# Performance work log

Hardware: AMD Instinct MI355X
Metric: run time of the kernel (lower is better)

## Reference

```python
"""One layer of a conditioned hybrid bidirectional encoder with parallel head groups, applied to two request groups that share the same parameters.

Inputs:
  x_prompt (BATCH, SEQ, D_MODEL), x_sample (DEC_BATCH, DEC_SEQ, D_MODEL)
  c_prompt (BATCH, D_MODEL), c_sample (DEC_BATCH, D_MODEL): per-sequence conditioning vectors
  per-layer weights are stacked with a leading DEPTH axis; rel_bias and g_final are shared.
Outputs: (y_prompt (BATCH, SEQ, D_MODEL), y_sample (DEC_BATCH, DEC_SEQ, D_MODEL)).

Layer: adaLN-modulated RMSNorm -> one combined input projection split into
  group A: windowed GQA (|q-k| <= 128) with learned per-head sink logit and T5 relative bias, in banded blocks
  group B: multi-head latent attention (compressed KV latent + decoupled rotary key), dense, swept over query blocks
-> concatenated head-group outputs -> one output projection -> gated residual;
then adaLN-modulated RMSNorm -> squared-ReLU MLP -> gated residual. Final RMSNorm.
"""
import math
import jax, jax.numpy as jnp
from jax import lax
import numpy as np

D_MODEL = 2048
BATCH = 8
SEQ = 2048
DEPTH = 1
DEC_BATCH = 1
DEC_SEQ = 16384

HEAD_DIM = 128
A_HEADS = 8
A_KV_HEADS = 2
A_GROUP = A_HEADS // A_KV_HEADS
WINDOW = 128
BLOCK = 128
N_BUCKETS = 32
MAX_DISTANCE = 128
B_HEADS = 8
KV_RANK = 512
QK_NOPE = 128
QK_ROPE = 64
V_DIM = 128
ROPE_THETA = 10000.0
D_FF = 4 * D_MODEL
EPS = 1e-6
NEG = -1e30

A_Q = A_HEADS * HEAD_DIM
A_KV = A_KV_HEADS * HEAD_DIM
B_QN = B_HEADS * QK_NOPE
B_QR = B_HEADS * QK_ROPE
D_IN = A_Q + 2 * A_KV + B_QN + B_QR + KV_RANK + QK_ROPE
D_MIX_OUT = A_HEADS * HEAD_DIM + B_HEADS * V_DIM


def rmsnorm(x, g):
    xf = x.astype(jnp.float32)
    y = xf * lax.rsqrt(jnp.mean(xf * xf, axis=-1, keepdims=True) + EPS)
    return (y * g.astype(jnp.float32)).astype(x.dtype)


def t5_bucket(rel):
    half = N_BUCKETS // 2
    max_exact = half // 2
    ret = jnp.where(rel > 0, half, 0)
    n = jnp.abs(rel)
    nf = jnp.maximum(n, 1).astype(jnp.float32)
    large = max_exact + (jnp.log(nf / max_exact) / math.log(MAX_DISTANCE / max_exact)
                         * (half - max_exact)).astype(jnp.int32)
    large = jnp.minimum(large, half - 1)
    return ret + jnp.where(n < max_exact, n, large)


def rope(x, pos):
    half = QK_ROPE // 2
    inv = ROPE_THETA ** (-jnp.arange(half, dtype=jnp.float32) / half)
    ang = pos.astype(jnp.float32)[:, None] * inv[None, :]
    cos = jnp.cos(ang)[:, None, :]
    sin = jnp.sin(ang)[:, None, :]
    xf = x.astype(jnp.float32)
    x1, x2 = xf[..., :half], xf[..., half:]
    return jnp.concatenate([x1 * cos - x2 * sin, x1 * sin + x2 * cos], axis=-1).astype(x.dtype)


def window_attention(q, k, v, sink, rel_bias):
    B, S = q.shape[0], q.shape[1]
    nb = S // BLOCK
    qb = q.reshape(B, nb, BLOCK, A_KV_HEADS, A_GROUP, HEAD_DIM)
    pad = ((0, 0), (BLOCK, BLOCK), (0, 0), (0, 0))
    kp = jnp.pad(k, pad).reshape(B, nb + 2, BLOCK, A_KV_HEADS, HEAD_DIM)
    vp = jnp.pad(v, pad).reshape(B, nb + 2, BLOCK, A_KV_HEADS, HEAD_DIM)
    kb = jnp.concatenate([kp[:, :-2], kp[:, 1:-1], kp[:, 2:]], axis=2)
    vb = jnp.concatenate([vp[:, :-2], vp[:, 1:-1], vp[:, 2:]], axis=2)
    s = jnp.einsum('bnqgrd,bnkgd->bngrqk', qb, kb,
                   preferred_element_type=jnp.float32) * (HEAD_DIM ** -0.5)
    q_off = jnp.arange(BLOCK)[:, None]
    k_off = jnp.arange(3 * BLOCK)[None, :] - BLOCK
    rel = k_off - q_off
    bias = rel_bias.astype(jnp.float32)[t5_bucket(rel)]
    bias = bias.transpose(2, 0, 1).reshape(A_KV_HEADS, A_GROUP, BLOCK, 3 * BLOCK)
    k_abs = jnp.arange(nb)[:, None] * BLOCK + k_off
    valid = (jnp.abs(rel) <= WINDOW)[None] & ((k_abs >= 0) & (k_abs < S))[:, None, :]
    s = jnp.where(valid[None, :, None, None], s + bias, NEG)
    sink_l = sink.astype(jnp.float32).reshape(A_KV_HEADS, A_GROUP)[None, None, :, :, None, None]
    m = jnp.maximum(jnp.max(s, axis=-1, keepdims=True), sink_l)
    p = jnp.exp(s - m)
    denom = jnp.sum(p, axis=-1, keepdims=True) + jnp.exp(sink_l - m)
    p = (p / denom).astype(v.dtype)
    o = jnp.einsum('bngrqk,bnkgd->bnqgrd', p, vb)
    return o.reshape(B, S, A_HEADS * HEAD_DIM)


def latent_attention(q_nope, q_rope, c_kv, k_rope, g_kv, w_kv_b):
    B, S = q_nope.shape[0], q_nope.shape[1]
    pos = jnp.arange(S)
    qr = rope(q_rope.reshape(B, S, B_HEADS, QK_ROPE), pos)
    kr = rope(k_rope[:, :, None, :], pos)[:, :, 0]
    kv = (rmsnorm(c_kv, g_kv) @ w_kv_b).reshape(B, S, B_HEADS, QK_NOPE + V_DIM)
    k_nope, v = kv[..., :QK_NOPE], kv[..., QK_NOPE:]
    qn = q_nope.reshape(B, S, B_HEADS, QK_NOPE)
    scale = (QK_NOPE + QK_ROPE) ** -0.5
    nb = S // BLOCK
    qn_b = qn.reshape(B, nb, BLOCK, B_HEADS, QK_NOPE).transpose(1, 0, 2, 3, 4)
    qr_b = qr.reshape(B, nb, BLOCK, B_HEADS, QK_ROPE).transpose(1, 0, 2, 3, 4)

    def attend(blk):
        qn_i, qr_i = blk
        s = (jnp.einsum('bqhd,bkhd->bhqk', qn_i, k_nope, preferred_element_type=jnp.float32)
             + jnp.einsum('bqhr,bkr->bhqk', qr_i, kr, preferred_element_type=jnp.float32)) * scale
        p = jax.nn.softmax(s, axis=-1).astype(v.dtype)
        return jnp.einsum('bhqk,bkhd->bqhd', p, v)

    o = lax.map(attend, (qn_b, qr_b))
    return o.transpose(1, 0, 2, 3, 4).reshape(B, S, B_HEADS * V_DIM)


def trunk(x, c, w_ada, b_ada, g_mix, w_in, sink, g_kv, w_kv_b, w_o,
          g_mlp, w_ff1, w_ff2, rel_bias, g_final):
    B, S, _ = x.shape
    splits = np.cumsum([A_Q, A_KV, A_KV, B_QN, B_QR, KV_RANK]).tolist()
    for l in range(DEPTH):
        mod = jax.nn.silu(c) @ w_ada[l] + b_ada[l]
        sh1, sc1, gt1, sh2, sc2, gt2 = jnp.split(mod[:, None, :], 6, axis=-1)
        h = rmsnorm(x, g_mix[l]) * (1 + sc1) + sh1
        proj = h @ w_in[l]
        qa, ka, va, qn, qr, ckv, kr = jnp.split(proj, splits, axis=-1)
        out_a = window_attention(qa.reshape(B, S, A_HEADS, HEAD_DIM),
                                 ka.reshape(B, S, A_KV_HEADS, HEAD_DIM),
                                 va.reshape(B, S, A_KV_HEADS, HEAD_DIM),
                                 sink[l], rel_bias)
        out_b = latent_attention(qn, qr, ckv, kr, g_kv[l], w_kv_b[l])
        x = x + gt1 * (jnp.concatenate([out_a, out_b], axis=-1) @ w_o[l])
        h = rmsnorm(x, g_mlp[l]) * (1 + sc2) + sh2
        f = jnp.square(jax.nn.relu(h @ w_ff1[l])) @ w_ff2[l]
        x = x + gt2 * f
    return rmsnorm(x, g_final)


def setup_inputs(seed: int = 0) -> dict:
    key = jax.random.key(seed)
    ks = jax.random.split(key, 20)
    f32 = jnp.float32

    def nrm(k, shape, scale):
        return jax.random.normal(k, shape, f32) * scale

    return {
        "x_prompt": nrm(ks[0], (BATCH, SEQ, D_MODEL), 1.0),
        "x_sample": nrm(ks[1], (DEC_BATCH, DEC_SEQ, D_MODEL), 1.0),
        "c_prompt": nrm(ks[2], (BATCH, D_MODEL), 1.0),
        "c_sample": nrm(ks[3], (DEC_BATCH, D_MODEL), 1.0),
        "w_ada": nrm(ks[4], (DEPTH, D_MODEL, 6 * D_MODEL), 0.5 * D_MODEL ** -0.5),
        "b_ada": nrm(ks[5], (DEPTH, 6 * D_MODEL), 0.02),
        "g_mix": 1.0 + nrm(ks[6], (DEPTH, D_MODEL), 0.02),
        "w_in": nrm(ks[7], (DEPTH, D_MODEL, D_IN), D_MODEL ** -0.5),
        "sink": nrm(ks[8], (DEPTH, A_HEADS), 0.5),
        "g_kv": 1.0 + nrm(ks[9], (DEPTH, KV_RANK), 0.02),
        "w_kv_b": nrm(ks[10], (DEPTH, KV_RANK, B_HEADS * (QK_NOPE + V_DIM)), KV_RANK ** -0.5),
        "w_o": nrm(ks[11], (DEPTH, D_MIX_OUT, D_MODEL), D_MIX_OUT ** -0.5),
        "g_mlp": 1.0 + nrm(ks[12], (DEPTH, D_MODEL), 0.02),
        "w_ff1": nrm(ks[13], (DEPTH, D_MODEL, D_FF), D_MODEL ** -0.5),
        "w_ff2": nrm(ks[14], (DEPTH, D_FF, D_MODEL), D_FF ** -0.5),
        "rel_bias": nrm(ks[15], (N_BUCKETS, A_HEADS), 0.5),
        "g_final": 1.0 + nrm(ks[16], (D_MODEL,), 0.02),
    }


def reference(x_prompt, x_sample, c_prompt, c_sample, w_ada, b_ada, g_mix, w_in, sink,
              g_kv, w_kv_b, w_o, g_mlp, w_ff1, w_ff2, rel_bias, g_final):
    y_prompt = trunk(x_prompt, c_prompt, w_ada, b_ada, g_mix, w_in, sink, g_kv, w_kv_b, w_o,
                     g_mlp, w_ff1, w_ff2, rel_bias, g_final)
    y_sample = trunk(x_sample, c_sample, w_ada, b_ada, g_mix, w_in, sink, g_kv, w_kv_b, w_o,
                     g_mlp, w_ff1, w_ff2, rel_bias, g_final)
    return (y_prompt, y_sample)
```

## Files before the change

### kernel.hip

```cpp
#include <hip/hip_runtime.h>
#include <hip/hip_cooperative_groups.h>
#include <cstdio>
#include <cstdint>
namespace cg = cooperative_groups;

#define LAS __attribute__((address_space(3)))
typedef unsigned short bf16_t;
typedef short bf16x8 __attribute__((ext_vector_type(8)));
typedef short s16x4 __attribute__((ext_vector_type(4)));
typedef float f32x4 __attribute__((ext_vector_type(4)));
typedef float f32x2 __attribute__((ext_vector_type(2)));
typedef float f32x16 __attribute__((ext_vector_type(16)));
typedef unsigned u32x4 __attribute__((ext_vector_type(4)));
typedef unsigned u32x2 __attribute__((ext_vector_type(2)));

constexpr int DM = 2048, NTOK = 32768, NPROMPT = 16384, SEQP = 2048, SEQS = 16384, DFF = 8192;
constexpr int LDP = 3840;
constexpr int C_QA = 0, C_QN = 1024, C_KA = 2048, C_VA = 2304, C_QR = 2560, C_CKV = 3072, C_KR = 3584;
constexpr int MODW = 6 * DM;
constexpr int FCH = 8192;
constexpr float EPS = 1e-6f;
constexpr float LOG2E = 1.4426950408889634f;

constexpr size_t WS_WIN = 0;
// ... 226 lines not shown
};
struct EpiFinal {
    static constexpr bool PERM = false, AFTER_DRAIN = true;
    float* out; const float* gate; const float* gfinal; float* sspart; int row_off; XcdBarrier bar;
    __device__ __forceinline__ void fused(f32x4 (&acc)[2][2][4][2], const Unit& u, int wr, int wc, int fr, int fq, LAS unsigned char* lds) const {
        LAS float* P = (LAS float*)lds;
        LAS float* S = (LAS float*)(lds + 4096);
        const int trow = row_off + u.pm * BM; const int batch = trow < NPROMPT ? (trow >> 11) : 8;
        const int row0 = trow + wr * 64 + fr, col0 = u.pn * BM + wc * 32 + 4 * fq;
        {
            const float* gp = gate + (size_t)batch * MODW + col0;
            f32x4 gv[2][2];
#pragma unroll
            for (int bj = 0; bj < 2; ++bj)
#pragma unroll
                for (int n = 0; n < 2; ++n) gv[bj][n] = *(const f32x4*)(gp + bj * HALF + n * 16);
            f32x4 xr[3][4];
#define FN_LOAD(buf, g) do { const float* src_ = out + (size_t)(row0 + ((g) >> 2) * HALF + ((g) & 3) * 16) * DM + col0; \
                _Pragma("unroll") for (int q_ = 0; q_ < 4; ++q_) xr[buf][q_] = *(const f32x4*)(src_ + (q_ >> 1) * HALF + (q_ & 1) * 16); } while (0)
            FN_LOAD(0, 0); FN_LOAD(1, 1);
#pragma unroll
            for (int g = 0; g < 8; ++g) { const int ai = g >> 2, m = g & 3; float sq = 0.f;
                if (g + 2 < 8) FN_LOAD((g + 2) % 3, g + 2);
#pragma unroll
                for (int bj = 0; bj < 2; ++bj)
#pragma unroll
                    for (int n = 0; n < 2; ++n) { const f32x4 v = xr[g % 3][bj * 2 + n] + gv[bj][n] * acc[ai][bj][m][n]; acc[ai][bj][m][n] = v;
                        sq += v[0] * v[0] + v[1] * v[1] + v[2] * v[2] + v[3] * v[3]; }
                sq += __shfl_xor(sq, 16); sq += __shfl_xor(sq, 32);
                if (fq == 0) P[(ai * HALF + wr * 64 + m * 16 + fr) * 4 + wc] = sq; }
#undef FN_LOAD
        }
        __syncthreads();
        if (threadIdx.x < 256) { const int r = threadIdx.x; sspart[(size_t)(trow + r) * 8 + u.pn] = (P[r * 4] + P[r * 4 + 1]) + (P[r * 4 + 2] + P[r * 4 + 3]); }
        xcd_barrier(bar);
        if (threadIdx.x < 256) { const int r = threadIdx.x; const f32x4 a = *(const f32x4*)(sspart + (size_t)(trow + r) * 8), b = *(const f32x4*)(sspart + (size_t)(trow + r) * 8 + 4);
            const float tot = ((a[0] + a[1]) + (a[2] + a[3])) + ((b[0] + b[1]) + (b[2] + b[3])); S[r] = rsqrtf(tot * (1.f / DM) + EPS); }
        __syncthreads();
        f32x4 gf[2][2];
#pragma unroll
        for (int bj = 0; bj < 2; ++bj)
#pragma unroll
            for (int n = 0; n < 2; ++n) gf[bj][n] = *(const f32x4*)(gfinal + col0 + bj * HALF + n * 16);
#pragma unroll
        for (int ai = 0; ai < 2; ++ai)
#pragma unroll
            for (int m = 0; m < 4; ++m) { const int r = ai * HALF + wr * 64 + m * 16 + fr; const float rs = S[r]; float* dst = out + (size_t)(trow + r) * DM + col0;
#pragma unroll
                for (int bj = 0; bj < 2; ++bj)
#pragma unroll
                    for (int n = 0; n < 2; ++n) *(f32x4*)(dst + bj * HALF + n * 16) = acc[ai][bj][m][n] * rs * gf[bj][n]; }
    }
};

template <class Epi>
__device__ __forceinline__ void gemm_phase(LAS unsigned char* lds, const Gemm g, const StaticOrder& S, const Epi& E) {
    int tid_ = threadIdx.x; asm volatile("" : "+v"(tid_));
    const int tid = tid_, wid = __builtin_amdgcn_readfirstlane(tid >> 6), lane = tid & 63, wr = wid >> 2, wc = wid & 3, fr = lane & 15, fq = lane >> 4;
    const int K = g.K, nt = K / BK, lda = g.lda;
    unsigned voffA[2], voffB[2];
#pragma unroll
    for (int i = 0; i < 2; ++i) { int R, C; stage_rc(tid * 16 + i * 8192, R, C); const int Rb = Epi::PERM ? ((R & ~31) + perm32(R & 31)) : R;
        voffA[i] = (unsigned)(R * lda + C) * 2u; voffB[i] = (unsigned)(Rb * K + C) * 2u; }
    const size_t kstep = (size_t)(BK * 2);
    const size_t hstepA = (size_t)HALF * lda * 2, hstepB = (size_t)HALF * K * 2;
    const size_t tstepA = 2 * hstepA, tstepB = 2 * hstepB;
    const unsigned ldsw = (unsigned)wid * 1024u;
    const int aoff = lds_byte(wr * 64 + fr, fq * 8), boff = lds_byte(wc * 32 + fr, fq * 8);
#define PG8_SA(b, h) (((b) * 2 + (h)) * HTB)
#define PG8_SB(b, h) ((4 + (b) * 2 + (h)) * HTB)
#define PG8_STAGE(bufoff, gbase, voff) do { _Pragma("unroll") for (int _i = 0; _i < 2; ++_i) \
        __builtin_amdgcn_global_load_lds((const unsigned*)((const char*)(gbase) + (voff)[_i]), (LAS unsigned*)(lds + (bufoff) + ldsw + _i * 8192), 16, 0, 0); } while (0)
#define PG8_LDA(dst, b, h) do { _Pragma("unroll") for (int m = 0; m < 4; ++m) _Pragma("unroll") for (int k = 0; k < 2; ++k) dst[m][k] = *(const LAS bf16x8*)(lds + PG8_SA(b, h) + aoff + m * 2048 + k * 1024); } while (0)
#define PG8_LDB(dst, b, h) do { _Pragma("unroll") for (int n = 0; n < 2; ++n) _Pragma("unroll") for (int k = 0; k < 2; ++k) dst[n][k] = *(const LAS bf16x8*)(lds + PG8_SB(b, h) + boff + n * 2048 + k * 1024); } while (0)
#define PG8_MMA(ai, bj, At, Bt) do { __builtin_amdgcn_s_setprio(1); _Pragma("unroll") for (int m = 0; m < 4; ++m) _Pragma("unroll") for (int n = 0; n < 2; ++n) _Pragma("unroll") for (int k = 0; k < 2; ++k) \
        acc[ai][bj][m][n] = __builtin_amdgcn_mfma_f32_16x16x32_bf16(Bt[n][k], At[m][k], acc[ai][bj][m][n], 0, 0, 0); __builtin_amdgcn_s_setprio(0); } while (0)
#define PG8_WAIT_V(n) asm volatile("s_waitcnt vmcnt(" #n ")" ::: "memory")
#define PG8_WAIT_L(n) asm volatile("s_waitcnt lgkmcnt(" #n ")" ::: "memory")
#define PG8_BAR __builtin_amdgcn_s_barrier()
#define PG8_SCHED __builtin_amdgcn_sched_barrier(0)
    Unit cur, nxt; int ui = 0;
    if (!S.next(0, cur)) return;
    f32x4 acc[2][2][4][2];
#pragma unroll
    for (int a = 0; a < 2; ++a)
#pragma unroll
        for (int b = 0; b < 2; ++b)
#pragma unroll
            for (int m = 0; m < 4; ++m)
#pragma unroll
                for (int n = 0; n < 2; ++n) acc[a][b][m][n] = (f32x4){0.f, 0.f, 0.f, 0.f};
    bf16x8 At[4][2], B0[2][2], B1[2][2];
    const char* cA = (const char*)g.A + (size_t)cur.pm * tstepA; const char* cB = (const char*)g.Bt + (size_t)cur.pn * tstepB;
    PG8_STAGE(PG8_SB(0, 0), cB, voffB); PG8_STAGE(PG8_SA(0, 0), cA, voffA); PG8_STAGE(PG8_SB(0, 1), cB + hstepB, voffB); PG8_STAGE(PG8_SA(0, 1), cA + hstepA, voffA);
    if (wr == 1) PG8_BAR;
    PG8_WAIT_V(4); PG8_BAR;
    PG8_STAGE(PG8_SB(1, 0), cB + kstep, voffB); PG8_STAGE(PG8_SA(1, 0), cA + kstep, voffA); PG8_STAGE(PG8_SB(1, 1), cB + hstepB + kstep, voffB);
    PG8_WAIT_V(6); PG8_BAR;
    for (;;) {
        const bool has_next = S.next(ui + 1, nxt);
        const char* nA = has_next ? (const char*)g.A + (size_t)nxt.pm * tstepA : cA; const char* nB = has_next ? (const char*)g.Bt + (size_t)nxt.pn * tstepB : cB;
        for (int t = 0; t < nt; t += 2) {
            const bool last = (t == nt - 2);
            const char* a1 = cA + (size_t)(t + 1) * kstep;
            const char* a2 = last ? nA : cA + (size_t)(t + 2) * kstep; const char* b2 = last ? nB : cB + (size_t)(t + 2) * kstep;
            const char* a3 = a2 + kstep; const char* b3 = b2 + kstep;
            PG8_LDB(B0, 0, 0); PG8_SCHED; PG8_LDA(At, 0, 0); PG8_STAGE(PG8_SA(1, 1), a1 + hstepA, voffA);
            PG8_WAIT_L(8); PG8_BAR; PG8_WAIT_L(0); PG8_MMA(0, 0, At, B0); PG8_BAR; PG8_SCHED;
            PG8_LDB(B1, 0, 1); PG8_STAGE(PG8_SB(0, 0), b2, voffB);
            PG8_BAR; PG8_WAIT_L(0); PG8_MMA(0, 1, At, B1); PG8_BAR;
            PG8_LDA(At, 0, 1); PG8_STAGE(PG8_SA(0, 0), a2, voffA);
            PG8_BAR; PG8_WAIT_L(0); PG8_MMA(1, 0, At, B0); PG8_BAR; PG8_SCHED;
            PG8_STAGE(PG8_SB(0, 1), b2 + hstepB, voffB);
            PG8_WAIT_V(6); PG8_BAR; PG8_MMA(1, 1, At, B1); PG8_BAR;
            PG8_LDB(B0, 1, 0); PG8_SCHED; PG8_LDA(At, 1, 0); PG8_STAGE(PG8_SA(0, 1), a2 + hstepA, voffA);
            PG8_WAIT_L(8); PG8_BAR; PG8_WAIT_L(0); PG8_MMA(0, 0, At, B0); PG8_BAR; PG8_SCHED;
            PG8_LDB(B1, 1, 1); PG8_STAGE(PG8_SB(1, 0), b3, voffB);
            PG8_BAR; PG8_WAIT_L(0); PG8_MMA(0, 1, At, B1); PG8_BAR;
            PG8_LDA(At, 1, 1); PG8_STAGE(PG8_SA(1, 0), a3, voffA);
            PG8_BAR; PG8_WAIT_L(0); PG8_MMA(1, 0, At, B0); PG8_BAR; PG8_SCHED;
            PG8_STAGE(PG8_SB(1, 1), b3 + hstepB, voffB);
            PG8_WAIT_V(6); PG8_BAR; PG8_MMA(1, 1, At, B1); PG8_BAR;
        }
        if constexpr (!Epi::AFTER_DRAIN) E(acc, cur, wr, wc, fr, fq);
        if (!has_next) break;
#pragma unroll
        for (int a = 0; a < 2; ++a)
#pragma unroll
            for (int b = 0; b < 2; ++b)
#pragma unroll
                for (int m = 0; m < 4; ++m)
#pragma unroll
                    for (int n = 0; n < 2; ++n) acc[a][b][m][n] = (f32x4){0.f, 0.f, 0.f, 0.f};
        cur = nxt; cA = nA; cB = nB; ++ui;
    }
    PG8_WAIT_V(0);
    if (wr == 0) PG8_BAR;
    PG8_BAR;
    if constexpr (Epi::AFTER_DRAIN) E.fused(acc, cur, wr, wc, fr, fq, lds);
#undef PG8_SA
#undef PG8_SB
#undef PG8_STAGE
#undef PG8_LDA
#undef PG8_LDB
#undef PG8_MMA
#undef PG8_WAIT_V
#undef PG8_WAIT_L
#undef PG8_BAR
#undef PG8_SCHED
}
}


#ifndef ATT_WHOLE_TILE
#define ATT_WHOLE_TILE 1
#endif
#ifndef ATT_SDEPTH
#define ATT_SDEPTH 2
#endif
namespace att {
constexpr int SHM_V = 16384, SHM_K = 16384, SHM_KR = 8192;
constexpr int OFF_V = 0, OFF_K = 49152, OFF_KR = 81920, OFF_WS = 98304, OFF_BL = 100352, OFF_QR = 103424, ATT_LDS_END = 136192;
constexpr float SCALE_A = 0.088388347648318440f;
constexpr float SCALE_B = 0.072168783648703220f;
constexpr float THR = 8.f;
#define KSWZ(row, colB) ((row) * 256 + ((colB) ^ (((row) & 15) << 4)))
#define KRSWZ(row, colB) ((row) * 128 + ((colB) ^ ((((row) >> 1) & 7) << 4)))
#define SBAR() __builtin_amdgcn_sched_barrier(0)
__device__ __forceinline__ int crow(int r, int hi) { return (r & 3) + 8 * (r >> 2) + 4 * hi; }
__device__ __forceinline__ bf16x8 ld8(const bf16_t* p) { return *reinterpret_cast<const bf16x8*>(p); }

template <int MODE>
__device__ __forceinline__ void partialSM(f32x16& p0, f32x16& p1, float& m_reg, float& mn, float& alpha, const float* bl, int idx0) {
    if constexpr (MODE == 1) {
        constexpr float C = SCALE_B * LOG2E;
        float pmax = p0[0];
#pragma unroll
        for (int r = 1; r < 16; ++r) pmax = fmaxf(pmax, p0[r]);
#pragma unroll
        for (int r = 0; r < 16; ++r) pmax = fmaxf(pmax, p1[r]);
        { auto rr = __builtin_amdgcn_permlane32_swap(__float_as_uint(pmax), __float_as_uint(pmax), false, false);
          pmax = fmaxf(__uint_as_float(rr[0]), __uint_as_float(rr[1])); }
        if (__builtin_expect(__all(pmax - m_reg <= THR / SCALE_B), 1)) { mn = m_reg; alpha = 1.f; }
        else { mn = fmaxf(m_reg, pmax); alpha = __builtin_amdgcn_exp2f((m_reg - mn) * C); m_reg = mn; }
        const float mnC = -mn * C;
#pragma unroll
        for (int r = 0; r < 16; ++r) p0[r] = fmaf(p0[r], C, mnC);
#pragma unroll
        for (int r = 0; r < 16; ++r) p1[r] = fmaf(p1[r], C, mnC);
#pragma unroll
        for (int r = 0; r < 16; ++r) p0[r] = __builtin_amdgcn_exp2f(p0[r]);
    } else {
        constexpr float C = SCALE_A * LOG2E;
#pragma unroll
        for (int r4 = 0; r4 < 4; ++r4) {
#pragma unroll
            for (int e = 0; e < 4; ++e) { const int r = r4 * 4 + e, off = e + 8 * r4; p0[r] = fmaf(p0[r], C, bl[idx0 + off]); p1[r] = fmaf(p1[r], C, bl[idx0 + 32 + off]); }
            asm volatile("" ::: "memory");
        }
        float pmax = p0[0];
#pragma unroll
        for (int r = 1; r < 16; ++r) pmax = fmaxf(pmax, p0[r]);
#pragma unroll
        for (int r = 0; r < 16; ++r) pmax = fmaxf(pmax, p1[r]);
        { auto rr = __builtin_amdgcn_permlane32_swap(__float_as_uint(pmax), __float_as_uint(pmax), false, false);
          pmax = fmaxf(__uint_as_float(rr[0]), __uint_as_float(rr[1])); }
        if (__builtin_expect(__all(pmax - m_reg <= THR * LOG2E), 1)) { mn = m_reg; alpha = 1.f; }
        else { mn = fmaxf(m_reg, pmax); alpha = __builtin_amdgcn_exp2f(m_reg - mn); m_reg = mn; }
#pragma unroll
        for (int r = 0; r < 16; ++r) p0[r] = __builtin_amdgcn_exp2f(p0[r] - mn);
#pragma unroll
        for (int r = 0; r < 16; ++r) p1[r] = p1[r] - mn;
    }
}
__device__ __forceinline__ void finishSM(f32x16& p0, f32x16& p1, float alpha, float& l_reg, bf16x8& pa0, bf16x8& pa1, bf16x8& pa2, bf16x8& pa3) {
#pragma unroll
    for (int r = 0; r < 16; ++r) p1[r] = __builtin_amdgcn_exp2f(p1[r]);
    float ps = 0;
#pragma unroll
    for (int r = 0; r < 16; ++r) ps += p0[r];
#pragma unroll
    for (int r = 0; r < 16; ++r) ps += p1[r];
    { auto rr = __builtin_amdgcn_permlane32_swap(__float_as_uint(ps), __float_as_uint(ps), false, false);
      ps = __uint_as_float(rr[0]) + __uint_as_float(rr[1]); }
    l_reg = l_reg * alpha + ps;
#define PK4(P, BASE, OUT) do { unsigned a0 = cvt_pk_bf16(P[BASE + 0], P[BASE + 1]), a1 = cvt_pk_bf16(P[BASE + 2], P[BASE + 3]);   \
    unsigned b0 = cvt_pk_bf16(P[BASE + 4], P[BASE + 5]), b1 = cvt_pk_bf16(P[BASE + 6], P[BASE + 7]);                              \
    auto r0 = __builtin_amdgcn_permlane32_swap(a0, b0, false, false); auto r1 = __builtin_amdgcn_permlane32_swap(a1, b1, false, false); \
    u32x4 w = {r0[0], r1[0], r0[1], r1[1]}; OUT = *reinterpret_cast<bf16x8*>(&w); } while (0)
    PK4(p0, 0, pa0); PK4(p0, 8, pa1); PK4(p1, 0, pa2); PK4(p1, 8, pa3);
#undef PK4
}
template <int MODE>
__device__ __forceinline__ void qkt(f32x16& p0, f32x16& p1, const char* Ks, const char* Krs, const bf16x8* qr, const char* QRw, int qsw, int r32, int hi) {
    p0 = f32x16{}; p1 = f32x16{};
#pragma unroll
    for (int d0 = 0; d0 < 8; ++d0) { const int cb = (d0 * 16 + hi * 8) * 2;
        bf16x8 b0 = *reinterpret_cast<const bf16x8*>(Ks + KSWZ(r32, cb));
        bf16x8 b1 = *reinterpret_cast<const bf16x8*>(Ks + KSWZ(32 + r32, cb));
        p0 = __builtin_amdgcn_mfma_f32_32x32x16_bf16(b0, qr[d0], p0, 0, 0, 0);
        p1 = __builtin_amdgcn_mfma_f32_32x32x16_bf16(b1, qr[d0], p1, 0, 0, 0); }
    if constexpr (MODE == 1) {
#pragma unroll
        for (int d0 = 0; d0 < 4; ++d0) { const int cb = (d0 * 16 + hi * 8) * 2;
            bf16x8 b0 = *reinterpret_cast<const bf16x8*>(Krs + KRSWZ(r32, cb));
            bf16x8 b1 = *reinterpret_cast<const bf16x8*>(Krs + KRSWZ(32 + r32, cb));
            const bf16x8 qv = *reinterpret_cast<const bf16x8*>(QRw + (cb ^ qsw));
            p0 = __builtin_amdgcn_mfma_f32_32x32x16_bf16(b0, qv, p0, 0, 0, 0);
            p1 = __builtin_amdgcn_mfma_f32_32x32x16_bf16(b1, qv, p1, 0, 0, 0); }
    }
}
__device__ __forceinline__ int v_st(int k, int c) { const int kk = (k & ~0xC) | ((k & 4) << 1) | ((k & 8) >> 1); return ((kk >> 3) * 4 + (c >> 5)) * 512 + ((kk & 7) * 32 + (c & 31)) * 2; }
__device__ __forceinline__ int v_rd_base(int lane) { return ((lane & 3) << 3) | (((lane >> 2) & 3) << 6) | (((lane >> 4) & 1) << 5) | (((lane >> 5) & 1) << 8); }
constexpr int v_rd_off(int d0, int ks, int half) { return d0 * 512 + ks * 4096 + half * 2048; }
template <int OFF> __device__ __forceinline__ s16x4 tr_read(int vb) {
    s16x4 r; asm volatile("ds_read_b64_tr_b16 %0, %1 offset:%2" : "=&v"(r) : "v"(vb), "i"(OFF) : "memory"); return r;
}
template <int D0> __device__ __forceinline__ void pv_one(f32x16& od, int vb, bf16x8 pa0, bf16x8 pa1, bf16x8 pa2, bf16x8 pa3) {
    const s16x4 l0 = tr_read<v_rd_off(D0, 0, 0)>(vb), h0 = tr_read<v_rd_off(D0, 0, 1)>(vb), l1 = tr_read<v_rd_off(D0, 1, 0)>(vb), h1 = tr_read<v_rd_off(D0, 1, 1)>(vb);
    const s16x4 l2 = tr_read<v_rd_off(D0, 2, 0)>(vb), h2 = tr_read<v_rd_off(D0, 2, 1)>(vb), l3 = tr_read<v_rd_off(D0, 3, 0)>(vb), h3 = tr_read<v_rd_off(D0, 3, 1)>(vb);
    asm volatile("s_waitcnt lgkmcnt(0)" ::: "memory"); SBAR();
#define PK(L, H) (bf16x8){L[0], L[1], L[2], L[3], H[0], H[1], H[2], H[3]}
    od = __builtin_amdgcn_mfma_f32_32x32x16_bf16(pa0, PK(l0, h0), od, 0, 0, 0);
    od = __builtin_amdgcn_mfma_f32_32x32x16_bf16(pa1, PK(l1, h1), od, 0, 0, 0);
    od = __builtin_amdgcn_mfma_f32_32x32x16_bf16(pa2, PK(l2, h2), od, 0, 0, 0);
    od = __builtin_amdgcn_mfma_f32_32x32x16_bf16(pa3, PK(l3, h3), od, 0, 0, 0);
#undef PK
}
__device__ __forceinline__ void pv_d0(f32x16* o, int vb, bf16x8 pa0, bf16x8 pa1, bf16x8 pa2, bf16x8 pa3) {
    pv_one<0>(o[0], vb, pa0, pa1, pa2, pa3); pv_one<1>(o[1], vb, pa0, pa1, pa2, pa3); pv_one<2>(o[2], vb, pa0, pa1, pa2, pa3); pv_one<3>(o[3], vb, pa0, pa1, pa2, pa3);
}

template <int MODE>
__device__ __forceinline__ void qk_half(f32x16& p, const char* Ks, const char* Krs, int rowoff, const bf16x8* qr, const char* QRw, int qsw, int r32, int hi) {
    p = f32x16{};
#pragma unroll
    for (int d0 = 0; d0 < 8; ++d0) { const int cb = (d0 * 16 + hi * 8) * 2;
        const bf16x8 b = *reinterpret_cast<const bf16x8*>(Ks + KSWZ(rowoff + r32, cb));
        p = __builtin_amdgcn_mfma_f32_32x32x16_bf16(b, qr[d0], p, 0, 0, 0); }
    if constexpr (MODE == 1) {
#pragma unroll
        for (int d0 = 0; d0 < 4; ++d0) { const int cb = (d0 * 16 + hi * 8) * 2;
            const bf16x8 b = *reinterpret_cast<const bf16x8*>(Krs + KRSWZ(rowoff + r32, cb));
            p = __builtin_amdgcn_mfma_f32_32x32x16_bf16(b, qr[8 + d0], p, 0, 0, 0); }
#ifdef XTRA_MFMA
        bf16x8 qz = {0, 0, 0, 0, 0, 0, 0, 0}; asm volatile("" : "+v"(qz));
#pragma unroll
        for (int e = 0; e < XTRA_MFMA; ++e) p = __builtin_amdgcn_mfma_f32_32x32x16_bf16(qr[e & 7], qz, p, 0, 0, 0);
#endif
    }
}
template <int MODE>
__device__ __forceinline__ void half_max(f32x16& p, float& m_reg, float& mn, float& alpha, const float* bl, int idx) {
    if constexpr (MODE == 0) {
        constexpr float C = SCALE_A * LOG2E;
#pragma unroll
        for (int r4 = 0; r4 < 4; ++r4) {
#pragma unroll
            for (int e = 0; e < 4; ++e) { const int r = r4 * 4 + e, off = e + 8 * r4; p[r] = fmaf(p[r], C, bl[idx + off]); }
        }
    }
    float pmax = fmaxf(p[0], p[1]);
#pragma unroll
    for (int r = 2; r < 16; ++r) pmax = fmaxf(pmax, p[r]);
    { auto rr = __builtin_amdgcn_permlane32_swap(__float_as_uint(pmax), __float_as_uint(pmax), false, false);
      pmax = fmaxf(__uint_as_float(rr[0]), __uint_as_float(rr[1])); }
    if constexpr (MODE == 1) {
        constexpr float C = SCALE_B * LOG2E;
        if (__builtin_expect(__all(pmax - m_reg <= THR / SCALE_B), 1)) { mn = m_reg; alpha = 1.f; }
        else { mn = fmaxf(m_reg, pmax); alpha = __builtin_amdgcn_exp2f((m_reg - mn) * C); m_reg = mn; }
    } else {
        if (__builtin_expect(__all(pmax - m_reg <= THR * LOG2E), 1)) { mn = m_reg; alpha = 1.f; }
        else { mn = fmaxf(m_reg, pmax); alpha = __builtin_amdgcn_exp2f(m_reg - mn); m_reg = mn; }
    }
}
template <int MODE>
__device__ __forceinline__ void half_exp(f32x16& p, float mn, float alpha, float& l_reg, bf16x8& paA, bf16x8& paB) {
    if constexpr (MODE == 1) {
        constexpr float C = SCALE_B * LOG2E; const float mnC = -mn * C;
#pragma unroll
        for (int r = 0; r < 16; ++r) p[r] = __builtin_amdgcn_exp2f(fmaf(p[r], C, mnC));
    } else {
#pragma unroll
        for (int r = 0; r < 16; ++r) p[r] = __builtin_amdgcn_exp2f(p[r] - mn);
    }
    float ps = 0;
#pragma unroll
    for (int r = 0; r < 16; ++r) ps += p[r];
    { auto rr = __builtin_amdgcn_permlane32_swap(__float_as_uint(ps), __float_as_uint(ps), false, false);
      ps = __uint_as_float(rr[0]) + __uint_as_float(rr[1]); }
    l_reg = l_reg * alpha + ps;
#define PK4N(P, BASE, OUT) do { unsigned a0 = cvt_pk_nv(P[BASE + 0], P[BASE + 1]), a1 = cvt_pk_nv(P[BASE + 2], P[BASE + 3]);   \
    unsigned b0 = cvt_pk_nv(P[BASE + 4], P[BASE + 5]), b1 = cvt_pk_nv(P[BASE + 6], P[BASE + 7]);                              \
    auto r0 = __builtin_amdgcn_permlane32_swap(a0, b0, false, false); auto r1 = __builtin_amdgcn_permlane32_swap(a1, b1, false, false); \
    u32x4 w = {r0[0], r1[0], r0[1], r1[1]}; OUT = *reinterpret_cast<bf16x8*>(&w); } while (0)
    PK4N(p, 0, paA); PK4N(p, 8, paB);
#undef PK4N
}
template <int H>
__device__ __forceinline__ void pv_half(f32x16* o, unsigned vl, bf16x8 paA, bf16x8 paB) {
    typedef LAS s16x4* trp;
#define TRR(d0, ks, half) __builtin_amdgcn_ds_read_tr16_b64_v4i16((trp)(vl + (unsigned)v_rd_off(d0, ks, half)))
#define PKV(L, Hh) (bf16x8){L[0], L[1], L[2], L[3], Hh[0], Hh[1], Hh[2], Hh[3]}
#pragma unroll
    for (int d0 = 0; d0 < 4; ++d0) {
        const s16x4 lA = TRR(d0, 2 * H, 0), hA = TRR(d0, 2 * H, 1), lB = TRR(d0, 2 * H + 1, 0), hB = TRR(d0, 2 * H + 1, 1);
        o[d0] = __builtin_amdgcn_mfma_f32_32x32x16_bf16(paA, PKV(lA, hA), o[d0], 0, 0, 0);
        o[d0] = __builtin_amdgcn_mfma_f32_32x32x16_bf16(paB, PKV(lB, hB), o[d0], 0, 0, 0);
    }
#undef TRR
#undef PKV
}

template <int MODE>
__device__ __forceinline__ void attn_item(const bf16_t* __restrict__ Qb, const bf16_t* __restrict__ Qrb, const bf16_t* __restrict__ Kh, const bf16_t* __restrict__ Krh,
                                          const bf16_t* __restrict__ Vh, bf16_t* __restrict__ Ob, int NT, int relbase, float m_init, float l_init, char* lds) {
    constexpr int LDK = MODE ? 2048 : LDP;
    constexpr int SDEPTH = 1;
    int tid_ = threadIdx.x; asm volatile("" : "+v"(tid_));
    const int tid = tid_, wid = tid >> 6, lane = tid & 63, r32 = lane & 31, hi = lane >> 5;
    char* V_lds = lds + OFF_V; char* K_lds = lds + OFF_K; char* KR_lds = lds + OFF_KR;
    float* ws = (float*)(lds + OFF_WS) + wid * 64; float* li_l = ws; float* al_l = ws + 32;
    const float* bl = (const float*)(lds + OFF_BL);
    float m_reg = m_init, l_reg = l_init; f32x16 o[4] = {}; bf16x8 qr[MODE ? 12 : 8];
    const bf16_t* Qw = Qb + (long)(wid * 32 + r32) * LDP + hi * 8;
#pragma unroll
    for (int d0 = 0; d0 < 8; ++d0) qr[d0] = ld8(Qw + d0 * 16);
    char* QR_lds = lds + OFF_QR; const int qrow = wid * 32 + r32;
    const char* QRw = QR_lds + qrow * 128; const int qsw = ((qrow >> 1) & 7) << 4;
    if constexpr (MODE == 1) {
        const bf16_t* Qrw = Qrb + (long)(wid * 32 + r32) * LDP + hi * 8;
#pragma unroll
        for (int d0 = 0; d0 < 4; ++d0) qr[8 + d0] = ld8(Qrw + d0 * 16);
    }
    const int widu = __builtin_amdgcn_readfirstlane(tid >> 6);
    LAS unsigned char* l3 = (LAS unsigned char*)lds;
    const unsigned wbase = (unsigned)widu * 1024u;
    int offK, offV, offKR;
    { const int row = tid >> 4, cpos = tid & 15; offK = row * LDK + ((cpos ^ (row & 15)) * 8); }
    { const int kkhi = tid >> 7, chi = (tid >> 5) & 3, w = tid & 31, kk = kkhi * 8 + (w >> 2), k = (kk & ~0xC) | ((kk & 4) << 1) | ((kk & 8) >> 1); offV = k * LDK + chi * 32 + (w & 3) * 8; }
    { const int row = tid >> 3, cpos = tid & 7; offKR = row * LDP + ((cpos ^ ((row >> 1) & 7)) * 8); }
    const int vb0 = (int)(uintptr_t)V_lds + v_rd_base(lane);
    const int idxw = relbase - wid * 32 - r32 + 384 + 4 * hi;
#define GLDS(gptr, ldsoff) __builtin_amdgcn_global_load_lds((const unsigned*)(gptr), (LAS unsigned*)(l3 + (ldsoff)), 16, 0, 0)
#define TLOAD(kb, vb_, k0) do { const bf16_t* kg_ = Kh + (long)(k0) * LDK + offK; const bf16_t* vg_ = Vh + (long)(k0) * LDK + offV; \
    GLDS(kg_, OFF_K + (kb) * SHM_K + wbase); GLDS(kg_ + 32 * LDK, OFF_K + (kb) * SHM_K + wbase + 8192u); \
    GLDS(vg_, OFF_V + (vb_) * SHM_V + wbase); GLDS(vg_ + 32 * LDK, OFF_V + (vb_) * SHM_V + wbase + 8192u); \
    if constexpr (MODE == 1) GLDS(Krh + (long)(k0) * LDP + offKR, OFF_KR + (kb) * SHM_KR + wbase); } while (0)
#define RESC(a) do { if (__any((a) < 1.f)) { if (hi == 0) al_l[r32] = (a); asm volatile("s_waitcnt lgkmcnt(0)" ::: "memory"); \
    _Pragma("unroll") for (int d = 0; d < 4; ++d) _Pragma("unroll") for (int r = 0; r < 16; ++r) o[d][r] *= al_l[crow(r, hi)]; } } while (0)
    f32x16 p0, p1; float mn0, mn1, al0, al1; bf16x8 pa0, pa1, pa2, pa3;
    const unsigned vl0 = (unsigned)(uintptr_t)(l3 + OFF_V) + (unsigned)v_rd_base(lane);
    int vcur = 0, vnext = 1;
    TLOAD(0, 0, 0); asm volatile("s_waitcnt vmcnt(0)" ::: "memory"); __syncthreads();
    for (int j = 0; j < NT; ++j) {
        const int b = j & 1;
        if (j + 1 < NT) TLOAD(b ^ 1, vnext, (j + 1) * 64);
        const char* Ks = K_lds + b * SHM_K; const char* Krs = KR_lds + b * SHM_KR; const unsigned vl = vl0 + (unsigned)(vcur * SHM_V);
#if ATT_WHOLE_TILE
        qk_half<MODE>(p0, Ks, Krs, 0, qr, QRw, qsw, r32, hi);
        qk_half<MODE>(p1, Ks, Krs, 32, qr, QRw, qsw, r32, hi);
        partialSM<MODE>(p0, p1, m_reg, mn0, al0, bl, idxw + 64 * j);
        RESC(al0);
        finishSM(p0, p1, al0, l_reg, pa0, pa1, pa2, pa3);
        pv_half<0>(o, vl, pa0, pa1);
        pv_half<1>(o, vl, pa2, pa3);
        (void)mn1; (void)al1;
#else
        qk_half<MODE>(p0, Ks, Krs, 0, qr, QRw, qsw, r32, hi);
        half_max<MODE>(p0, m_reg, mn0, al0, bl, idxw + 64 * j);
        RESC(al0);
        qk_half<MODE>(p1, Ks, Krs, 32, qr, QRw, qsw, r32, hi);
        half_exp<MODE>(p0, mn0, al0, l_reg, pa0, pa1);
        half_max<MODE>(p1, m_reg, mn1, al1, bl, idxw + 64 * j + 32);
        pv_half<0>(o, vl, pa0, pa1);
        half_exp<MODE>(p1, mn1, al1, l_reg, pa2, pa3);
        RESC(al1);
        pv_half<1>(o, vl, pa2, pa3);
#endif
        asm volatile("s_waitcnt vmcnt(0)" ::: "memory");
        __syncthreads();
        vcur = vnext; vnext = vnext == 2 ? 0 : vnext + 1;
    }
    if (hi == 0) li_l[r32] = l_reg; asm volatile("s_waitcnt lgkmcnt(0)" ::: "memory");
    float rli[16];
#pragma unroll
    for (int r = 0; r < 16; ++r) rli[r] = __builtin_amdgcn_rcpf(li_l[crow(r, hi)]);
    __syncthreads();
    char* stg = lds + wid * 8704;
#pragma unroll
    for (int r = 0; r < 16; ++r) { const int orow = crow(r, hi);
#pragma unroll
        for (int d0 = 0; d0 < 4; ++d0) *(bf16_t*)(stg + orow * 272 + (d0 * 32 + r32) * 2) = f2bf(o[d0][r] * rli[r]); }
    asm volatile("s_waitcnt lgkmcnt(0)" ::: "memory");
    bf16_t* Ow = Ob + (long)(wid * 32 + (lane >> 4)) * LDP + (lane & 15) * 8;
    const char* srd = stg + (lane >> 4) * 272 + (lane & 15) * 16;
#pragma unroll
    for (int i = 0; i < 8; ++i) *(u32x4*)(Ow + (long)(i * 4) * LDP) = *(const u32x4*)(srd + i * 4 * 272);
#undef GLDS
#undef TLOAD
#undef RESC
}
}

__device__ __forceinline__ int win_dst_row(int n0) {
    if (n0 < 1024) return n0;
    if (n0 < 1536) return n0 + 1024;
    if (n0 < 2560) return n0 - 512;
    return n0;
}

__device__ __forceinline__ void phase0(const Params& p, unsigned char* lds_) {
    const int tid = threadIdx.x;
    bf16_t* wt_in = (bf16_t*)(p.ws + WS_WIN);
    for (int i = blockIdx.x * 512 + tid; i < 192 * DM * 2 / 16; i += gridDim.x * 512) ((u32x4*)(wt_in + (size_t)3648 * DM))[i] = (u32x4){0u, 0u, 0u, 0u};
    float* tile = (float*)lds_;
    constexpr int T_IN = 32 * 57, T_KVB = 8 * 32, T_O = 32 * 32, T_FF1 = 32 * 128, T_FF2 = 128 * 32, T_ALL = T_IN + T_KVB + T_O + T_FF1 + T_FF2;
    for (int t = blockIdx.x; t < T_ALL; t += gridDim.x) {
        const float* src; bf16_t* dst; int K, N, tt = t; bool isin = false;
        if (tt < T_IN) { src = p.w_in; dst = wt_in; K = 2048; N = 3648; isin = true; }
        else if ((tt -= T_IN) < T_KVB) { src = p.w_kv_b; dst = (bf16_t*)(p.ws + WS_WKVB); K = 512; N = 2048; }
        else if ((tt -= T_KVB) < T_O) { src = p.w_o; dst = (bf16_t*)(p.ws + WS_WO); K = 2048; N = 2048; }
        else if ((tt -= T_O) < T_FF1) { src = p.w_ff1; dst = (bf16_t*)(p.ws + WS_WFF1); K = 2048; N = 8192; }
        else { tt -= T_FF1; src = p.w_ff2; dst = (bf16_t*)(p.ws + WS_WFF2); K = 8192; N = 2048; }
        const int nkt = K / 64, kt = tt % nkt, nti = tt / nkt, k0 = kt * 64, n0 = nti * 64;
        const int d0 = isin ? win_dst_row(n0) : n0;
        { const int r = tid >> 4, c4 = tid & 15;
#pragma unroll
          for (int i = 0; i < 2; ++i) { const int k = r + 32 * i; const f32x4 v = *(const f32x4*)(src + (size_t)(k0 + k) * N + n0 + c4 * 4);
              tile[k * 65 + c4 * 4 + 0] = v[0]; tile[k * 65 + c4 * 4 + 1] = v[1]; tile[k * 65 + c4 * 4 + 2] = v[2]; tile[k * 65 + c4 * 4 + 3] = v[3]; } }
        __syncthreads();
        { const int n = tid >> 3, kc = tid & 7; float v[8];
#pragma unroll
          for (int j = 0; j < 8; ++j) v[j] = tile[(kc * 8 + j) * 65 + n];
          u32x4 w; w.x = cvt_pk_bf16(v[0], v[1]); w.y = cvt_pk_bf16(v[2], v[3]); w.z = cvt_pk_bf16(v[4], v[5]); w.w = cvt_pk_bf16(v[6], v[7]);
          *(u32x4*)(dst + (size_t)(d0 + n) * K + k0 + kc * 8) = w; }
        __syncthreads();
    }
    float* sl = (float*)lds_;
    float* red = sl + 9 * 2048;
    for (int i = tid; i < 9 * 2048; i += 512) { const float v = i < 8 * 2048 ? p.c_prompt[i] : p.c_sample[i - 8 * 2048]; sl[i] = v / (1.f + __expf(-v)); }
    __syncthreads();
    float* mod = (float*)(p.ws + WS_MOD);
    for (int cgp = blockIdx.x; cgp < 256; cgp += gridDim.x) {
        if (tid < 384) {
            const int cq = tid % 12, kg = tid / 12, j0 = cgp * 48 + cq * 4;
            f32x4 acc[9];
#pragma unroll
            for (int b = 0; b < 9; ++b) acc[b] = (f32x4){0.f, 0.f, 0.f, 0.f};
#pragma unroll 8
            for (int k = kg * 64; k < kg * 64 + 64; ++k) { const f32x4 w = *(const f32x4*)(p.w_ada + (size_t)k * MODW + j0);
#pragma unroll
                for (int b = 0; b < 9; ++b) acc[b] += sl[b * 2048 + k] * w; }
#pragma unroll
            for (int b = 0; b < 9; ++b)
#pragma unroll
                for (int e = 0; e < 4; ++e) red[(kg * 9 + b) * 48 + cq * 4 + e] = acc[b][e];
        }
        __syncthreads();
        for (int i = tid; i < 432; i += 512) { const int b = i / 48, j = i % 48; float s = p.b_ada[cgp * 48 + j];
            for (int kg = 0; kg < 32; ++kg) s += red[(kg * 9 + b) * 48 + j];
            mod[b * MODW + cgp * 48 + j] = s; }
        __syncthreads();
    }
}

template <int KIND>
__device__ __forceinline__ void rows_norm(const Params& p, bf16_t* dst) {
    const int wid = threadIdx.x >> 6, lane = threadIdx.x & 63;
    const float* mod = (const float*)(p.ws + WS_MOD);
    const float* g = KIND == 0 ? p.g_mix : (KIND == 1 ? p.g_mlp : p.g_final);
    for (int grp = blockIdx.x * 8 + wid; grp < NTOK / 16; grp += gridDim.x * 8) {
        const int rbase = grp * 16; const int batch = rbase < NPROMPT ? (rbase >> 11) : 8;
        const float* mb = mod + (size_t)batch * MODW + (KIND == 0 ? 0 : 3 * DM);
        f32x4 mv[8], sv[8];
#pragma unroll
        for (int i = 0; i < 8; ++i) { const int col = i * 256 + lane * 4; mv[i] = *(const f32x4*)(g + col);
            if (KIND < 2) { mv[i] = mv[i] * (1.f + *(const f32x4*)(mb + DM + col)); sv[i] = *(const f32x4*)(mb + col); } else sv[i] = (f32x4){0.f, 0.f, 0.f, 0.f}; }
#pragma unroll 1
        for (int r2 = 0; r2 < 8; ++r2) {
            f32x4 v[2][8];
#pragma unroll
            for (int h = 0; h < 2; ++h) { const int row = rbase + 2 * r2 + h;
                const float* src = KIND == 0 ? (row < NPROMPT ? p.x_prompt + (size_t)row * DM : p.x_sample + (size_t)(row - NPROMPT) * DM) : p.out + (size_t)row * DM;
#pragma unroll
                for (int i = 0; i < 8; ++i) v[h][i] = *(const f32x4*)(src + i * 256 + lane * 4); }
#pragma unroll
            for (int h = 0; h < 2; ++h) { const int row = rbase + 2 * r2 + h;
                float ss = 0.f;
#pragma unroll
                for (int i = 0; i < 8; ++i) ss += v[h][i][0] * v[h][i][0] + v[h][i][1] * v[h][i][1] + v[h][i][2] * v[h][i][2] + v[h][i][3] * v[h][i][3];
                ss = wave_sum(ss);
                const float rstd = rsqrtf(ss * (1.f / DM) + EPS);
#pragma unroll
                for (int i = 0; i < 8; ++i) { const int col = i * 256 + lane * 4; const f32x4 y = v[h][i] * rstd * mv[i] + sv[i];
                    if (KIND < 2) { u32x2 w; w.x = cvt_pk_bf16(y[0], y[1]); w.y = cvt_pk_bf16(y[2], y[3]); *(u32x2*)(dst + (size_t)row * DM + col) = w; }
                    else *(f32x4*)(p.out + (size_t)row * DM + col) = y; } }
        }
    }
}

__device__ __forceinline__ void phase1_side(const Params& p, unsigned char* lds_) {
    const int wid = threadIdx.x >> 6, lane = threadIdx.x & 63;
    float* ss2 = (float*)(p.ws + WS_SS2);
    for (int i = blockIdx.x * 512 + threadIdx.x; i < NTOK; i += gridDim.x * 512) ss2[i] = 0.f;
    const float* mod = (const float*)(p.ws + WS_MOD); const bf16_t* w1t = (const bf16_t*)(p.ws + WS_WFF1); float* b2 = (float*)(p.ws + WS_B2);
    float* sl = (float*)lds_;
    for (int i = threadIdx.x; i < 9 * DM / 4; i += 512) { const int b = i / (DM / 4), k4 = i % (DM / 4); *(f32x4*)(sl + b * DM + k4 * 4) = *(const f32x4*)(mod + (size_t)b * MODW + 3 * DM + k4 * 4); }
    __syncthreads();
    for (int n = blockIdx.x * 8 + wid; n < DFF; n += gridDim.x * 8) {
        float w[32];
#pragma unroll
        for (int i = 0; i < 4; ++i) { const u32x4 v = *(const u32x4*)(w1t + (size_t)n * DM + i * 512 + lane * 8);
#pragma unroll
            for (int j = 0; j < 4; ++j) { w[i * 8 + 2 * j] = __uint_as_float(v[j] << 16); w[i * 8 + 2 * j + 1] = __uint_as_float(v[j] & 0xffff0000u); } }
        float acc[9];
#pragma unroll
        for (int b = 0; b < 9; ++b) { float a = 0.f;
#pragma unroll
            for (int i = 0; i < 4; ++i) { const f32x4 s0 = *(const f32x4*)(sl + b * DM + i * 512 + lane * 8), s1 = *(const f32x4*)(sl + b * DM + i * 512 + lane * 8 + 4);
                a += s0[0] * w[i * 8] + s0[1] * w[i * 8 + 1] + s0[2] * w[i * 8 + 2] + s0[3] * w[i * 8 + 3] + s1[0] * w[i * 8 + 4] + s1[1] * w[i * 8 + 5] + s1[2] * w[i * 8 + 6] + s1[3] * w[i * 8 + 7]; }
            acc[b] = a; asm volatile("" ::: "memory"); }
#pragma unroll
        for (int b = 0; b < 9; ++b) acc[b] = wave_sum(acc[b]);
        if (lane == 0) {
#pragma unroll
            for (int b = 0; b < 9; ++b) b2[(size_t)b * DFF + n] = acc[b]; }
    }
    __syncthreads();
}

__device__ __forceinline__ void phase_rope(const Params& p) {
    const int wid = threadIdx.x >> 6, lane = threadIdx.x & 63, i32 = lane & 31;
    bf16_t* proj = (bf16_t*)(p.ws + WS_PROJ);
    const double inv = exp2(-(double)i32 * (13.287712379549449 / 32.0));
    f32x4 g0 = *(const f32x4*)(p.g_kv + lane * 8), g1 = *(const f32x4*)(p.g_kv + lane * 8 + 4);
// ... 173 lines not shown
```

Measured before the change: 4.839 ms.

## Software-pipeline attention loop: overlap next tile's QK^T with current softmax and PV

Restructures the attention main loop into a two-stage ping-pong: the QK^T MFMAs for tile j+1 are issued alongside the softmax finish and PV of tile j, using two score register sets and a rotating triple V buffer. The rope-query operand is also read from registers instead of LDS inside qkt. The aim is to hide exp/permlane softmax latency behind matrix-core work. It raises register pressure and adds prologue/epilogue code, and an unused helper referencing cvt_pk_nv is introduced.

```diff
diff --git a/kernel.hip b/kernel.hip
--- a/kernel.hip
+++ b/kernel.hip
@@ -402,9 +402,6 @@
 }
 
 
-#ifndef ATT_WHOLE_TILE
-#define ATT_WHOLE_TILE 1
-#endif
 #ifndef ATT_SDEPTH
 #define ATT_SDEPTH 2
 #endif
@@ -481,6 +478,24 @@
     PK4(p0, 0, pa0); PK4(p0, 8, pa1); PK4(p1, 0, pa2); PK4(p1, 8, pa3);
 #undef PK4
 }
+__device__ __forceinline__ void finishSM_unused_nv(f32x16& p0, f32x16& p1, float alpha, float& l_reg, bf16x8& pa0, bf16x8& pa1, bf16x8& pa2, bf16x8& pa3) {
+#pragma unroll
+    for (int r = 0; r < 16; ++r) p1[r] = __builtin_amdgcn_exp2f(p1[r]);
+    float ps = 0;
+#pragma unroll
+    for (int r = 0; r < 16; ++r) ps += p0[r];
+#pragma unroll
+    for (int r = 0; r < 16; ++r) ps += p1[r];
+    { auto rr = __builtin_amdgcn_permlane32_swap(__float_as_uint(ps), __float_as_uint(ps), false, false);
+      ps = __uint_as_float(rr[0]) + __uint_as_float(rr[1]); }
+    l_reg = l_reg * alpha + ps;
+#define PK4N(P, BASE, OUT) do { unsigned a0 = cvt_pk_nv(P[BASE + 0], P[BASE + 1]), a1 = cvt_pk_nv(P[BASE + 2], P[BASE + 3]);   \
+    unsigned b0 = cvt_pk_nv(P[BASE + 4], P[BASE + 5]), b1 = cvt_pk_nv(P[BASE + 6], P[BASE + 7]);                              \
+    auto r0 = __builtin_amdgcn_permlane32_swap(a0, b0, false, false); auto r1 = __builtin_amdgcn_permlane32_swap(a1, b1, false, false); \
+    u32x4 w = {r0[0], r1[0], r0[1], r1[1]}; OUT = *reinterpret_cast<bf16x8*>(&w); } while (0)
+    PK4N(p0, 0, pa0); PK4N(p0, 8, pa1); PK4N(p1, 0, pa2); PK4N(p1, 8, pa3);
+#undef PK4N
+}
 template <int MODE>
 __device__ __forceinline__ void qkt(f32x16& p0, f32x16& p1, const char* Ks, const char* Krs, const bf16x8* qr, const char* QRw, int qsw, int r32, int hi) {
     p0 = f32x16{}; p1 = f32x16{};
@@ -495,9 +510,8 @@
         for (int d0 = 0; d0 < 4; ++d0) { const int cb = (d0 * 16 + hi * 8) * 2;
             bf16x8 b0 = *reinterpret_cast<const bf16x8*>(Krs + KRSWZ(r32, cb));
             bf16x8 b1 = *reinterpret_cast<const bf16x8*>(Krs + KRSWZ(32 + r32, cb));
-            const bf16x8 qv = *reinterpret_cast<const bf16x8*>(QRw + (cb ^ qsw));
-            p0 = __builtin_amdgcn_mfma_f32_32x32x16_bf16(b0, qv, p0, 0, 0, 0);
-            p1 = __builtin_amdgcn_mfma_f32_32x32x16_bf16(b1, qv, p1, 0, 0, 0); }
+            p0 = __builtin_amdgcn_mfma_f32_32x32x16_bf16(b0, qr[8 + d0], p0, 0, 0, 0);
+            p1 = __builtin_amdgcn_mfma_f32_32x32x16_bf16(b1, qr[8 + d0], p1, 0, 0, 0); }
     }
 }
 __device__ __forceinline__ int v_st(int k, int c) { const int kk = (k & ~0xC) | ((k & 4) << 1) | ((k & 8) >> 1); return ((kk >> 3) * 4 + (c >> 5)) * 512 + ((kk & 7) * 32 + (c & 31)) * 2; }
@@ -639,39 +653,40 @@
     if constexpr (MODE == 1) GLDS(Krh + (long)(k0) * LDP + offKR, OFF_KR + (kb) * SHM_KR + wbase); } while (0)
 #define RESC(a) do { if (__any((a) < 1.f)) { if (hi == 0) al_l[r32] = (a); asm volatile("s_waitcnt lgkmcnt(0)" ::: "memory"); \
     _Pragma("unroll") for (int d = 0; d < 4; ++d) _Pragma("unroll") for (int r = 0; r < 16; ++r) o[d][r] *= al_l[crow(r, hi)]; } } while (0)
-    f32x16 p0, p1; float mn0, mn1, al0, al1; bf16x8 pa0, pa1, pa2, pa3;
+    f32x16 pA0, pA1, pB0, pB1; float mnA, mnB, alA, alB; bf16x8 pa0, pa1, pa2, pa3;
     const unsigned vl0 = (unsigned)(uintptr_t)(l3 + OFF_V) + (unsigned)v_rd_base(lane);
-    int vcur = 0, vnext = 1;
+#define QK2(P0, P1, kb) qkt<MODE>(P0, P1, K_lds + (kb) * SHM_K, KR_lds + (kb) * SHM_KR, qr, QRw, qsw, r32, hi)
+#define PV2(vbuf) pv_d0(o, vb0 + (vbuf) * SHM_V, pa0, pa1, pa2, pa3)
+#define TBAR() do { asm volatile("s_waitcnt vmcnt(0)" ::: "memory"); __syncthreads(); } while (0)
+    int vprev = 0, vcur = 1, vnext = 2;
     TLOAD(0, 0, 0); asm volatile("s_waitcnt vmcnt(0)" ::: "memory"); __syncthreads();
-    for (int j = 0; j < NT; ++j) {
-        const int b = j & 1;
-        if (j + 1 < NT) TLOAD(b ^ 1, vnext, (j + 1) * 64);
-        const char* Ks = K_lds + b * SHM_K; const char* Krs = KR_lds + b * SHM_KR; const unsigned vl = vl0 + (unsigned)(vcur * SHM_V);
-#if ATT_WHOLE_TILE
-        qk_half<MODE>(p0, Ks, Krs, 0, qr, QRw, qsw, r32, hi);
-        qk_half<MODE>(p1, Ks, Krs, 32, qr, QRw, qsw, r32, hi);
-        partialSM<MODE>(p0, p1, m_reg, mn0, al0, bl, idxw + 64 * j);
-        RESC(al0);
-        finishSM(p0, p1, al0, l_reg, pa0, pa1, pa2, pa3);
-        pv_half<0>(o, vl, pa0, pa1);
-        pv_half<1>(o, vl, pa2, pa3);
-        (void)mn1; (void)al1;
-#else
-        qk_half<MODE>(p0, Ks, Krs, 0, qr, QRw, qsw, r32, hi);
-        half_max<MODE>(p0, m_reg, mn0, al0, bl, idxw + 64 * j);
-        RESC(al0);
-        qk_half<MODE>(p1, Ks, Krs, 32, qr, QRw, qsw, r32, hi);
-        half_exp<MODE>(p0, mn0, al0, l_reg, pa0, pa1);
-        half_max<MODE>(p1, m_reg, mn1, al1, bl, idxw + 64 * j + 32);
-        pv_half<0>(o, vl, pa0, pa1);
-        half_exp<MODE>(p1, mn1, al1, l_reg, pa2, pa3);
-        RESC(al1);
-        pv_half<1>(o, vl, pa2, pa3);
-#endif
-        asm volatile("s_waitcnt vmcnt(0)" ::: "memory");
-        __syncthreads();
-        vcur = vnext; vnext = vnext == 2 ? 0 : vnext + 1;
-    }
+    if (1 < NT) TLOAD(1, 1, 64);
+    QK2(pA0, pA1, 0); partialSM<MODE>(pA0, pA1, m_reg, mnA, alA, bl, idxw);
+    RESC(alA);
+    TBAR();
+    for (int j = 1; j + 1 < NT; j += 2) {
+        if (j + 1 < NT) TLOAD(0, vnext, (j + 1) * 64);
+        SBAR(); QK2(pB0, pB1, 1); finishSM(pA0, pA1, alA, l_reg, pa0, pa1, pa2, pa3); SBAR();
+        PV2(vprev); partialSM<MODE>(pB0, pB1, m_reg, mnB, alB, bl, idxw + 64 * j);
+        RESC(alB);
+        TBAR();
+        { const int t_ = vprev; vprev = vcur; vcur = vnext; vnext = t_; }
+        if (j + 2 < NT) TLOAD(1, vnext, (j + 2) * 64);
+        SBAR(); QK2(pA0, pA1, 0); finishSM(pB0, pB1, alB, l_reg, pa0, pa1, pa2, pa3); SBAR();
+        PV2(vprev); partialSM<MODE>(pA0, pA1, m_reg, mnA, alA, bl, idxw + 64 * (j + 1));
+        RESC(alA);
+        TBAR();
+        { const int t_ = vprev; vprev = vcur; vcur = vnext; vnext = t_; }
+    }
+    SBAR(); QK2(pB0, pB1, 1); finishSM(pA0, pA1, alA, l_reg, pa0, pa1, pa2, pa3); SBAR();
+    PV2(vprev); partialSM<MODE>(pB0, pB1, m_reg, mnB, alB, bl, idxw + 64 * (NT - 1));
+    RESC(alB);
+    finishSM(pB0, pB1, alB, l_reg, pa0, pa1, pa2, pa3);
+    PV2(vcur);
+    __syncthreads();
+#undef QK2
+#undef PV2
+#undef TBAR
     if (hi == 0) li_l[r32] = l_reg; asm volatile("s_waitcnt lgkmcnt(0)" ::: "memory");
     float rli[16];
 #pragma unroll
```

New measurement: 4.744 ms, median of 3. -2.0%, faster.
